# Optimization experiments

Measured on AMD Instinct MI355X. Metric: run time of the kernel, lower is better.

## Reference

```python
"""Two post-norm DeepNorm layers of a conditioned hybrid decoder trunk.

Each layer applies three sub-layers:
  macaron half-step SwiGLU FFN -> parallel-head-group token mixer -> macaron half-step SwiGLU FFN.
Every sub-layer: x <- LayerNorm(alpha * x + w * (1 + gate_c) * f(x * (1 + scale_c) + shift_c)).
The adaLN shift/scale/gate come from the per-sequence conditioning vector c.
The mixer uses ONE combined input projection whose columns are split between two mixers:
  * 8 heads of causal LongNet dilated sliding-window attention with partial rotary
    (branches (128,1), (512,4), (2048,16), merged per position by softmax denominators);
  * 4 heads of HGRN2 gated linear recurrence (state 128x128 per head, layer-dependent
    forget lower bound), evaluated in chunkwise form.
The two head-group outputs are concatenated and passed through ONE output projection.

Inputs:  x (BATCH, SEQ, D_MODEL) f32, c (BATCH, D_MODEL) f32, positions (BATCH, SEQ) int32,
         plus per-layer parameters stacked on a leading DEPTH axis.
Output:  (BATCH, SEQ, D_MODEL)
"""
import jax, jax.numpy as jnp
from jax import lax
import numpy as np

D_MODEL = 1024
BATCH = 8
SEQ = 8192
DEPTH = 2

ATTN_WIDTH = D_MODEL // 2
HGRN_WIDTH = D_MODEL - ATTN_WIDTH
HEAD_DIM = 64
N_ATTN_HEADS = ATTN_WIDTH // HEAD_DIM
HGRN_EXPAND = 128
N_HGRN_HEADS = HGRN_WIDTH // HGRN_EXPAND
HGRN_HEAD_DIM = HGRN_WIDTH // N_HGRN_HEADS
DILATED_CONFIGS = ((128, 1), (512, 4), (2048, 16))
ATTN_BLOCK = 128
ROPE_THETA = 500000.0
ROPE_DIM = HEAD_DIM // 4
HGRN_CHUNK = 64
D_FF = 2816
FFN_RES_WEIGHT = 0.5
DEEPNORM_ALPHA = (2 * DEPTH) ** 0.25
DEEPNORM_BETA = (8 * DEPTH) ** -0.25
LN_EPS = 1e-5
RMS_EPS = 1e-6
N_SUBLAYERS = 3
IN_SPLITS = [int(s) for s in np.cumsum([ATTN_WIDTH] * 3 + [HGRN_WIDTH] * 3)]
IN_COLS = 3 * ATTN_WIDTH + 4 * HGRN_WIDTH


def layer_norm(x, g, b):
    xf = x.astype(jnp.float32)
    mu = jnp.mean(xf, axis=-1, keepdims=True)
    var = jnp.mean(jnp.square(xf - mu), axis=-1, keepdims=True)
    return ((xf - mu) * lax.rsqrt(var + LN_EPS) * g + b).astype(x.dtype)


def modulate(x, shift, scale):
    return x * (1 + scale[:, None, :]) + shift[:, None, :]


def swiglu_ffn(h, w_in, w_out):
    g, u = jnp.split(h @ w_in, 2, axis=-1)
    return (jax.nn.silu(g) * u) @ w_out


def partial_rope(t, pos):
    half = ROPE_DIM // 2
    inv_freq = ROPE_THETA ** (-jnp.arange(half, dtype=jnp.float32) * 2.0 / ROPE_DIM)
    ang = pos.astype(jnp.float32)[:, None, :, None] * inv_freq
    cos = jnp.cos(ang).astype(t.dtype)
    sin = jnp.sin(ang).astype(t.dtype)
    t1, t2, rest = t[..., :half], t[..., half:ROPE_DIM], t[..., ROPE_DIM:]
    return jnp.concatenate([t1 * cos - t2 * sin, t2 * cos + t1 * sin, rest], axis=-1)


def dilated_branch(q, k, v, window, dilation):
    '''Causal dilated sliding window: query t attends to t, t-d, t-2d, ..., t-window.
    Positions are regrouped by residue t mod d, so keys are gathered by stride and the
    pattern becomes a contiguous band of width window/d + 1 along the dilated axis.
    Returns normalised output (B,H,S,hd) and log-sum-exp (B,H,S).'''
    B, H, S, hd = q.shape
    L = S // dilation
    wm = window // dilation
    nb = -(-L // ATTN_BLOCK)
    lp = nb * ATTN_BLOCK

    def res_view(t):
        return t.reshape(B, H, L, dilation, hd).transpose(0, 1, 3, 2, 4)

    qr = jnp.pad(res_view(q), ((0, 0), (0, 0), (0, 0), (0, lp - L), (0, 0)))
    kr = jnp.pad(res_view(k), ((0, 0), (0, 0), (0, 0), (ATTN_BLOCK, lp - L), (0, 0)))
    vr = jnp.pad(res_view(v), ((0, 0), (0, 0), (0, 0), (ATTN_BLOCK, lp - L), (0, 0)))

    def banded(t):
        prev = t[..., :lp, :].reshape(B, H, dilation, nb, ATTN_BLOCK, hd)
        cur = t[..., ATTN_BLOCK:, :].reshape(B, H, dilation, nb, ATTN_BLOCK, hd)
        return jnp.concatenate([prev, cur], axis=-2)

    kb, vb = banded(kr), banded(vr)
    qb = qr.reshape(B, H, dilation, nb, ATTN_BLOCK, hd)
    s = jnp.einsum('bhrnqe,bhrnke->bhrnqk', qb, kb, preferred_element_type=jnp.float32)
    qi = jnp.arange(ATTN_BLOCK)[:, None] + ATTN_BLOCK
    ki = jnp.arange(2 * ATTN_BLOCK)[None, :]
    dist = qi - ki
    key_m = jnp.arange(nb)[:, None, None] * ATTN_BLOCK - ATTN_BLOCK + ki[None]
    mask = (dist >= 0) & (dist <= wm) & (key_m >= 0)
    s = jnp.where(mask, s, -jnp.inf)
    mx = jnp.max(s, axis=-1, keepdims=True)
    p = jnp.exp(s - mx)
    den = jnp.sum(p, axis=-1, keepdims=True)
    o = jnp.einsum('bhrnqk,bhrnke->bhrnqe', p.astype(v.dtype), vb,
                   preferred_element_type=jnp.float32) / den
    lse = (mx + jnp.log(den))[..., 0]
    o = o.reshape(B, H, dilation, lp, hd)[:, :, :, :L].transpose(0, 1, 3, 2, 4).reshape(B, H, S, hd)
    lse = lse.reshape(B, H, dilation, lp)[:, :, :, :L].transpose(0, 1, 3, 2).reshape(B, H, S)
    return o, lse


def dilated_attention(q, k, v):
    outs, lses = zip(*[dilated_branch(q, k, v, w, d) for (w, d) in DILATED_CONFIGS])
    wts = jax.nn.softmax(jnp.stack(lses), axis=0)
    return jnp.sum(jnp.stack(outs) * wts[..., None], axis=0)


def hgrn2_scan(q, k, v, log_f):
    '''Chunkwise gated linear recurrence S_t = diag(f_t) S_{t-1} + k_t v_t^T, o_t = S_t^T q_t.
    q, k, log_f: (B,S,H,dk); v: (B,S,H,dv); all float32. Returns (B,S,H,dv).'''
    B, S, H, dk = q.shape
    dv = v.shape[-1]
    nc = S // HGRN_CHUNK

    def chunks(t):
        return t.reshape(B, nc, HGRN_CHUNK, H, t.shape[-1]).transpose(1, 0, 3, 2, 4)

    causal = jnp.tril(jnp.ones((HGRN_CHUNK, HGRN_CHUNK), dtype=bool))[:, :, None]

    def step(state, inp):
        qc, kc, vc, ac = inp
        b = jnp.cumsum(ac, axis=2)
        decay = jnp.exp(jnp.where(causal, b[:, :, :, None, :] - b[:, :, None, :, :], -jnp.inf))
        attn = jnp.einsum('bhtd,bhsd,bhtsd->bhts', qc, kc, decay)
        o = (jnp.einsum('bhts,bhse->bhte', attn, vc)
             + jnp.einsum('bhtd,bhde->bhte', qc * jnp.exp(b), state))
        b_last = b[:, :, -1:, :]
        state = (jnp.exp(b_last[:, :, 0, :, None]) * state
                 + jnp.einsum('bhsd,bhse->bhde', kc * jnp.exp(b_last - b), vc))
        return state, o

    state0 = jnp.zeros((B, H, dk, dv), jnp.float32)
    _, o = lax.scan(step, state0, (chunks(q), chunks(k), chunks(v), chunks(log_f)))
    return o.transpose(1, 0, 3, 2, 4).reshape(B, S, H, dv)


def hgrn2_mixer(hq, hf, hi, hg, lb, norm_w):
    B, S, _ = hq.shape
    shp = (B, S, N_HGRN_HEADS, HGRN_EXPAND)
    q = jax.nn.silu(hq.astype(jnp.float32)).reshape(shp)
    fp = hf.astype(jnp.float32).reshape(shp)
    log_f = jnp.logaddexp(jnp.log(lb), jnp.log1p(-lb) + jax.nn.log_sigmoid(fp))
    k = (1 - lb) * jax.nn.sigmoid(-fp)
    v = hi.astype(jnp.float32).reshape(B, S, N_HGRN_HEADS, HGRN_HEAD_DIM)
    o = hgrn2_scan(q, k, v, log_f)
    o = o * lax.rsqrt(jnp.mean(jnp.square(o), axis=-1, keepdims=True) + RMS_EPS)
    o = o * norm_w.reshape(N_HGRN_HEADS, HGRN_HEAD_DIM)
    o = o.reshape(B, S, HGRN_WIDTH) * jax.nn.silu(hg.astype(jnp.float32))
    return o.astype(hq.dtype)


def hybrid_mixer(h, pos, w_in, w_out, norm_w, lb):
    B, S, _ = h.shape
    aq, ak, av, hq, hf, hi, hg = jnp.split(h @ w_in, IN_SPLITS, axis=-1)

    def heads(t):
        return t.reshape(B, S, N_ATTN_HEADS, HEAD_DIM).transpose(0, 2, 1, 3)

    q = partial_rope(heads(aq), pos) * (HEAD_DIM ** -0.5)
    k = partial_rope(heads(ak), pos)
    v = heads(av)
    ao = dilated_attention(q, k, v).astype(h.dtype).transpose(0, 2, 1, 3).reshape(B, S, ATTN_WIDTH)
    go = hgrn2_mixer(hq, hf, hi, hg, lb, norm_w)
    return jnp.concatenate([ao, go], axis=-1) @ w_out


def post_norm_update(x, y, gate, g, b, res_weight):
    return layer_norm(DEEPNORM_ALPHA * x + res_weight * (1 + gate[:, None, :]) * y, g, b)


def setup_inputs(seed: int = 0) -> dict:
    key = jax.random.key(seed)
    ks = jax.random.split(key, 16)
    nrm = jax.random.normal
    x = nrm(ks[0], (BATCH, SEQ, D_MODEL), jnp.float32)
    c = nrm(ks[1], (BATCH, D_MODEL), jnp.float32)
    positions = jnp.broadcast_to(jnp.arange(SEQ, dtype=jnp.int32)[None, :], (BATCH, SEQ))
    ln_g = 1.0 + 0.02 * nrm(ks[2], (DEPTH, N_SUBLAYERS, D_MODEL), jnp.float32)
    ln_b = 0.02 * nrm(ks[3], (DEPTH, N_SUBLAYERS, D_MODEL), jnp.float32)
    ada_w = nrm(ks[4], (DEPTH, D_MODEL, N_SUBLAYERS * 3 * D_MODEL), jnp.float32) * (0.1 * D_MODEL ** -0.5)
    ada_b = 0.02 * nrm(ks[5], (DEPTH, N_SUBLAYERS * 3 * D_MODEL), jnp.float32)
    ffn1_w_in = nrm(ks[6], (DEPTH, D_MODEL, 2 * D_FF), jnp.float32) * D_MODEL ** -0.5
    ffn1_w_out = nrm(ks[7], (DEPTH, D_FF, D_MODEL), jnp.float32) * (D_FF ** -0.5 * DEEPNORM_BETA)
    ffn2_w_in = nrm(ks[8], (DEPTH, D_MODEL, 2 * D_FF), jnp.float32) * D_MODEL ** -0.5
    ffn2_w_out = nrm(ks[9], (DEPTH, D_FF, D_MODEL), jnp.float32) * (D_FF ** -0.5 * DEEPNORM_BETA)
    mix_w_in = nrm(ks[10], (DEPTH, D_MODEL, IN_COLS), jnp.float32) * D_MODEL ** -0.5
    mix_w_out = nrm(ks[11], (DEPTH, D_MODEL, D_MODEL), jnp.float32) * (D_MODEL ** -0.5 * DEEPNORM_BETA)
    hgrn_norm_w = 1.0 + 0.02 * nrm(ks[12], (DEPTH, HGRN_WIDTH), jnp.float32)
    hgrn_lb_logits = 0.5 * nrm(ks[13], (DEPTH, HGRN_WIDTH), jnp.float32)
    return {'x': x, 'c': c, 'positions': positions, 'ln_g': ln_g, 'ln_b': ln_b,
            'ada_w': ada_w, 'ada_b': ada_b,
            'ffn1_w_in': ffn1_w_in, 'ffn1_w_out': ffn1_w_out,
            'ffn2_w_in': ffn2_w_in, 'ffn2_w_out': ffn2_w_out,
            'mix_w_in': mix_w_in, 'mix_w_out': mix_w_out,
            'hgrn_norm_w': hgrn_norm_w, 'hgrn_lb_logits': hgrn_lb_logits}


def reference(x, c, positions, ln_g, ln_b, ada_w, ada_b, ffn1_w_in, ffn1_w_out,
              ffn2_w_in, ffn2_w_out, mix_w_in, mix_w_out, hgrn_norm_w, hgrn_lb_logits):
    B = x.shape[0]
    lb_all = jnp.cumsum(jax.nn.softmax(hgrn_lb_logits.astype(jnp.float32), axis=0), axis=0)
    lb_all = lb_all - lb_all[0:1]
    cond = jax.nn.silu(c)
    for l in range(DEPTH):
        ada = (cond @ ada_w[l] + ada_b[l]).reshape(B, N_SUBLAYERS, 3, D_MODEL)
        h = modulate(x, ada[:, 0, 0], ada[:, 0, 1])
        x = post_norm_update(x, swiglu_ffn(h, ffn1_w_in[l], ffn1_w_out[l]), ada[:, 0, 2],
                             ln_g[l, 0], ln_b[l, 0], FFN_RES_WEIGHT)
        h = modulate(x, ada[:, 1, 0], ada[:, 1, 1])
        lb = lb_all[l].reshape(N_HGRN_HEADS, HGRN_EXPAND)
        y = hybrid_mixer(h, positions, mix_w_in[l], mix_w_out[l], hgrn_norm_w[l], lb)
        x = post_norm_update(x, y, ada[:, 1, 2], ln_g[l, 1], ln_b[l, 1], 1.0)
        h = modulate(x, ada[:, 2, 0], ada[:, 2, 1])
        x = post_norm_update(x, swiglu_ffn(h, ffn2_w_in[l], ffn2_w_out[l]), ada[:, 2, 2],
                             ln_g[l, 2], ln_b[l, 2], FFN_RES_WEIGHT)
    return x
```

## Files before the change

### kernel.hip

```cpp
#include <hip/hip_runtime.h>
#include <hip/hip_cooperative_groups.h>
#include <cstdio>
#include <cstdint>
#include <cmath>
namespace cg = cooperative_groups;
namespace pg8 {
#define PG8_LAS __attribute__((address_space(3)))
typedef unsigned short bf16_t;
typedef short bf16x8 __attribute__((ext_vector_type(8)));
typedef float f32x4 __attribute__((ext_vector_type(4)));
typedef unsigned u32x4 __attribute__((ext_vector_type(4)));
constexpr int BM = 256, BK = 64, HALF = 128, HTB = HALF * BK * 2  , STAGE_BYTES = 8 * HTB, NXCD = 8, WGM = 8;

__host__ __device__ __forceinline__ int lds_byte(int r, int c) { const int st = (r >> 4) * 2 + (c >> 5), rr = r & 15, cc = c & 31, ob = rr * 64 + cc * 2; return st * 1024 + (ob ^ (((ob >> 9) & 1) << 5)); }
__host__ __device__ __forceinline__ void stage_rc(int b, int& R, int& C) { const int st = b / 1024, sb = b % 1024, swz = sb ^ (((sb >> 9) & 1) << 5); R = (st >> 1) * 16 + swz / 64; C = (st & 1) * 32 + (swz % 64) / 2; }
__host__ __device__ __forceinline__ int perm32(int rho) { const int n = rho >> 4, i = rho & 15; return 8 * (i >> 2) + 4 * n + (i & 3); }

struct Unit { int pm, pn; };
struct Gemm { const bf16_t* A; const bf16_t* Bt; int M, N, K; };

struct StaticOrder {
    int nM, nN, nwg, G, c;
    __host__ __device__ void init(int M, int N, int G_, int c_) { nM = M / BM; nN = N / BM; nwg = nM * nN; G = G_; c = c_; }
    __host__ __device__ bool next(int i, Unit& u) const {
// ... 206 lines not shown
            if (last && has_next) S.a_ready(nxt);
            if constexpr (SP2) {
            PG8_LDB(B0, 0, 0); PG8_LDB(B1, 0, 1); PG8_SCHED; PG8_LDA(At, 0, 0); PG8_STAGE(PG8_SA(1, 1), a1 + hstep, voffA);
            PG8_WAIT_V(8); PG8_WAIT_L(0); PG8_BAR; PG8_MMA(0, 0, At, B0); PG8_MMA(0, 1, At, B1); PG8_BAR; PG8_SCHED;
            PG8_LDA(At, 0, 1); PG8_STAGE(PG8_SB(0, 0), b2, voffB); PG8_STAGE(PG8_SB(0, 1), b2 + hstep, voffB); PG8_STAGE(PG8_SA(0, 0), a2, voffA);
            PG8_WAIT_V(8); PG8_WAIT_L(0); PG8_BAR; PG8_MMA(1, 0, At, B0); PG8_MMA(1, 1, At, B1); PG8_BAR; PG8_SCHED;
            PG8_LDB(B0, 1, 0); PG8_LDB(B1, 1, 1); PG8_SCHED; PG8_LDA(At, 1, 0); PG8_STAGE(PG8_SA(0, 1), a2 + hstep, voffA);
            PG8_WAIT_V(8); PG8_WAIT_L(0); PG8_BAR; PG8_MMA(0, 0, At, B0); PG8_MMA(0, 1, At, B1); PG8_BAR; PG8_SCHED;
            PG8_LDA(At, 1, 1); PG8_STAGE(PG8_SB(1, 0), b3, voffB); PG8_STAGE(PG8_SB(1, 1), b3 + hstep, voffB); PG8_STAGE(PG8_SA(1, 0), a3, voffA);
            PG8_WAIT_V(8); PG8_WAIT_L(0); PG8_BAR; PG8_MMA(1, 0, At, B0); PG8_MMA(1, 1, At, B1); PG8_BAR; PG8_SCHED;
            } else {
            PG8_LDB(B0, 0, 0); PG8_SCHED; PG8_LDA(At, 0, 0); PG8_STAGE(PG8_SA(1, 1), a1 + hstep, voffA);
            PG8_WAIT_L(8); PG8_BAR; PG8_WAIT_L(0); PG8_MMA(0, 0, At, B0); PG8_BAR; PG8_SCHED;
            PG8_LDB(B1, 0, 1); PG8_STAGE(PG8_SB(0, 0), b2, voffB);
            PG8_BAR; PG8_WAIT_L(0); PG8_MMA(0, 1, At, B1); PG8_BAR;
            PG8_LDA(At, 0, 1); PG8_STAGE(PG8_SA(0, 0), a2, voffA);
            PG8_BAR; PG8_WAIT_L(0); PG8_MMA(1, 0, At, B0); PG8_BAR; PG8_SCHED;
            PG8_STAGE(PG8_SB(0, 1), b2 + hstep, voffB);
            PG8_WAIT_V(6); PG8_BAR; PG8_MMA(1, 1, At, B1); PG8_BAR;
            PG8_LDB(B0, 1, 0); PG8_SCHED; PG8_LDA(At, 1, 0); PG8_STAGE(PG8_SA(0, 1), a2 + hstep, voffA);
            PG8_WAIT_L(8); PG8_BAR; PG8_WAIT_L(0); PG8_MMA(0, 0, At, B0); PG8_BAR; PG8_SCHED;
            PG8_LDB(B1, 1, 1); PG8_STAGE(PG8_SB(1, 0), b3, voffB);
            PG8_BAR; PG8_WAIT_L(0); PG8_MMA(0, 1, At, B1); PG8_BAR;
            PG8_LDA(At, 1, 1); PG8_STAGE(PG8_SA(1, 0), a3, voffA);
            PG8_BAR; PG8_WAIT_L(0); PG8_MMA(1, 0, At, B0); PG8_BAR; PG8_SCHED;
            PG8_STAGE(PG8_SB(1, 1), b3 + hstep, voffB);
            PG8_WAIT_V(6); PG8_BAR; PG8_MMA(1, 1, At, B1); PG8_BAR;
            }
        }
        if constexpr (ALIGN_EPI) { if (wr == 0) PG8_BAR; }
        if constexpr (!Epi::AFTER_DRAIN) { E(acc, cur, wr, wc, fr, fq); S.done(cur); }
        if (!has_next) break;
#pragma unroll
        for (int a = 0; a < 2; ++a)
#pragma unroll
            for (int b = 0; b < 2; ++b)
#pragma unroll
                for (int m = 0; m < 4; ++m)
#pragma unroll
                    for (int n = 0; n < 2; ++n) acc[a][b][m][n] = (f32x4){0.f, 0.f, 0.f, 0.f};
        cur = nxt; cA = nA; cB = nB; ++ui;
        if constexpr (ALIGN_EPI) { if (wr == 1) PG8_BAR; }
    }
    PG8_WAIT_V(0);
    if constexpr (!ALIGN_EPI) { if (wr == 0) PG8_BAR; }
    PG8_BAR;
    if constexpr (Epi::AFTER_DRAIN) { E.fused(acc, cur, wr, wc, fr, fq, lds, wid, lane); S.done(cur); }
#undef PG8_SA
#undef PG8_SB
#undef PG8_STAGE
#undef PG8_LDA
#undef PG8_LDB
#undef PG8_MMA
#undef PG8_WAIT_V
#undef PG8_WAIT_L
#undef PG8_BAR
#undef PG8_SCHED
}
}

#define LAS __attribute__((address_space(3)))
typedef unsigned short bf16;
typedef unsigned v4u __attribute__((ext_vector_type(4)));
typedef unsigned v2u __attribute__((ext_vector_type(2)));
typedef float f32x4 __attribute__((ext_vector_type(4)));
typedef float f32x2v __attribute__((ext_vector_type(2)));
typedef float f32x16 __attribute__((ext_vector_type(16)));
typedef short bf16x8 __attribute__((ext_vector_type(8)));
typedef short s16x4 __attribute__((ext_vector_type(4)));
typedef short v4i16_t __attribute__((ext_vector_type(4)));

constexpr int NB = 8, SEQ = 8192, M = NB * SEQ, D = 1024, FF = 2816, NIN = 3584, NADA = 9216;
constexpr float LN_EPS = 1e-5f, RMS_EPS = 1e-6f, DN_ALPHA = 1.41421356237309515f;
constexpr size_t MiB = 1u << 20;
constexpr size_t WS_ADA = 0, WS_STATS = 1 * MiB, WS_LB = 1 * MiB + 512 * 1024, WS_ROPE = 2 * MiB, WS_HDEC = 6 * MiB, WS_ML = 8 * MiB;
constexpr size_t WS_W = 16 * MiB;
constexpr size_t W_LAYER = 42 * MiB, W_1IN = 0, W_1OUT = 11 * MiB, W_2IN = 11 * MiB + 5632 * 1024, W_2OUT = 22 * MiB + 5632 * 1024, W_MIN = 33 * MiB, W_MOUT = 40 * MiB;
constexpr size_t WS_H = 112 * MiB;
constexpr size_t WS_BIG = 240 * MiB;
constexpr size_t WS_DS = 688 * MiB;
constexpr size_t WS_OP = 816 * MiB;
constexpr size_t WS_END = 944 * MiB;
constexpr size_t SEG = (size_t)65536 * 512;
constexpr int LDS_BYTES = 163840;

__device__ __forceinline__ unsigned f2bf(float f) { unsigned u = __builtin_bit_cast(unsigned, f); return (u + 0x7fffu + ((u >> 16) & 1u)) >> 16; }
__device__ __forceinline__ unsigned pk2(float lo, float hi) { return pg8::cvt_pk_bf16(lo, hi); }
__device__ __forceinline__ float bf2f(unsigned short v) { return __builtin_bit_cast(float, (unsigned)v << 16); }
__device__ __forceinline__ float h2f(unsigned short v) { return (float)__builtin_bit_cast(_Float16, v); }
__device__ __forceinline__ float wave_sum(float v) {
#pragma unroll
    for (int o = 1; o < 64; o <<= 1) v += __shfl_xor(v, o);
    return v;
}
#define LDS_WAIT() asm volatile("s_waitcnt lgkmcnt(0)" ::: "memory")
#define GAS __attribute__((address_space(1)))
template <class T> __device__ __forceinline__ T gld(const void* p) { return *(const GAS T*)p; }
template <class T> __device__ __forceinline__ void gst(void* p, T v) { *(GAS T*)p = v; }

struct Args { const void* in[15]; float* out; unsigned char* ws; float invf[8]; int ph_lo, ph_hi; };

__device__ __forceinline__ void transpose_item(const float* W, int K, int N, bf16* WT, LAS float* scr, int item, int lane, bool swiglu) {
    const int nblk = N / 32, kb = item / nblk, nb = item % nblk, k0 = 64 * kb, n0 = 32 * nb;
    int sc0 = n0;
    if (swiglu) { const int pn = n0 >> 8, w = n0 & 255; sc0 = (w >> 7) * FF + pn * 128 + (w & 127); }
#pragma unroll 8
    for (int i = 0; i < 32; ++i) { const int kk = 2 * i + (lane >> 5); scr[kk * 33 + (lane & 31)] = W[(size_t)(k0 + kk) * N + sc0 + (lane & 31)]; }
    LDS_WAIT();
    const int c = lane & 7;
#pragma unroll
    for (int j = 0; j < 4; ++j) { const int n = (lane >> 3) + 8 * j; const LAS float* s = scr + (8 * c) * 33 + n;
        v4u o; o.x = pk2(s[0 * 33], s[1 * 33]); o.y = pk2(s[2 * 33], s[3 * 33]); o.z = pk2(s[4 * 33], s[5 * 33]); o.w = pk2(s[6 * 33], s[7 * 33]);
        *(v4u*)(WT + (size_t)(n0 + n) * K + k0 + 8 * c) = o; }
    LDS_WAIT();
}

__device__ __forceinline__ void prologue_phase(const Args& a, LAS unsigned char* lds, int tid, int lane, int wave, int G) {
    unsigned char* ws = a.ws;
    const int gw = blockIdx.x * 8 + wave, NGW = G * 8;
    {
        LAS float* scr = (LAS float*)(lds + wave * 16384);
        constexpr int I_FI = 16 * 176, I_FO = 44 * 32, I_MI = 16 * 112, I_MO = 16 * 32, I_L = 2 * I_FI + 2 * I_FO + I_MI + I_MO;
        for (int it = gw; it < 2 * I_L; it += NGW) {
            const int l = it / I_L; int r = it % I_L;
            unsigned char* wl = ws + WS_W + (size_t)l * W_LAYER;
            if (r < I_FI) { transpose_item((const float*)a.in[7] + (size_t)l * D * 2 * FF, D, 2 * FF, (bf16*)(wl + W_1IN), scr, r, lane, true); continue; } r -= I_FI;
            if (r < I_FI) { transpose_item((const float*)a.in[9] + (size_t)l * D * 2 * FF, D, 2 * FF, (bf16*)(wl + W_2IN), scr, r, lane, true); continue; } r -= I_FI;
            if (r < I_FO) { transpose_item((const float*)a.in[8] + (size_t)l * FF * D, FF, D, (bf16*)(wl + W_1OUT), scr, r, lane, false); continue; } r -= I_FO;
            if (r < I_FO) { transpose_item((const float*)a.in[10] + (size_t)l * FF * D, FF, D, (bf16*)(wl + W_2OUT), scr, r, lane, false); continue; } r -= I_FO;
            if (r < I_MI) { transpose_item((const float*)a.in[11] + (size_t)l * D * NIN, D, NIN, (bf16*)(wl + W_MIN), scr, r, lane, false); continue; } r -= I_MI;
            transpose_item((const float*)a.in[12] + (size_t)l * D * D, D, D, (bf16*)(wl + W_MOUT), scr, r, lane, false);
        }
    }
    __syncthreads();
    {
        const float* cin = (const float*)a.in[1]; const float* aw = (const float*)a.in[5]; const float* ab = (const float*)a.in[6];
        float* ada = (float*)(ws + WS_ADA);
        LAS float* red = (LAS float*)lds;
        for (int it = blockIdx.x; it < 512; it += G) {
            const int l = it >> 8, n0 = (it & 255) * 36;
            float acc[8];
#pragma unroll
            for (int b = 0; b < 8; ++b) acc[b] = 0.f;
            if (lane < 36) {
                const float* wp = aw + ((size_t)l * D + wave * 128) * NADA + n0 + lane;
#pragma unroll 8
                for (int k = 0; k < 128; ++k) {
                    const float w = wp[(size_t)k * NADA];
#pragma unroll
                    for (int b = 0; b < 8; ++b) { const float cv = cin[b * D + wave * 128 + k]; acc[b] += cv * __builtin_amdgcn_rcpf(1.f + __expf(-cv)) * w; }
                }
#pragma unroll
                for (int b = 0; b < 8; ++b) red[(wave * 8 + b) * 36 + lane] = acc[b];
            }
            __syncthreads();
            if (tid < 288) { const int b = tid / 36, n = tid % 36; float s = ab[l * NADA + n0 + n];
#pragma unroll
                for (int w = 0; w < 8; ++w) s += red[(w * 8 + b) * 36 + n];
                ada[((size_t)l * 8 + b) * NADA + n0 + n] = s; }
            __syncthreads();
        }
    }
    {
        const float* lg = (const float*)a.in[14]; float* lbv = (float*)(ws + WS_LB);
        const int gt = blockIdx.x * 512 + tid;
        if (gt < 9) ((unsigned*)(ws + WS_LB + 8192))[64 * gt] = 0u;
        if (gt < 512) { const float l0 = lg[gt], l1 = lg[512 + gt]; lbv[gt] = 0.f; lbv[512 + gt] = 1.f / (1.f + __expf(l0 - l1)); }
    }
    {
        const int* pos = (const int*)a.in[2]; float* rope = (float*)(ws + WS_ROPE);
        for (int r = blockIdx.x * 512 + tid; r < M; r += G * 512) {
            const float pf = (float)pos[r];
            f32x4 cv[2], sv[2];
#pragma unroll
            for (int j = 0; j < 8; ++j) {
                const float ang = pf * a.invf[j];
                const double rev = (double)ang * 0.15915494309189535; const float fr = (float)(rev - floor(rev));
                cv[j >> 2][j & 3] = __builtin_amdgcn_cosf(fr); sv[j >> 2][j & 3] = __builtin_amdgcn_sinf(fr);
            }
            *(f32x4*)(rope + (size_t)r * 16) = cv[0]; *(f32x4*)(rope + (size_t)r * 16 + 4) = cv[1];
            *(f32x4*)(rope + (size_t)r * 16 + 8) = sv[0]; *(f32x4*)(rope + (size_t)r * 16 + 12) = sv[1];
        }
    }
}

template <int MODE>
__device__ __forceinline__ void lnmod_phase(const float* src, float* dst, float* stats, bf16* H, const float* lng, const float* lnb, const float* ada_mod  , int lane, int wave, int G) {
    const int gw = blockIdx.x * 8 + wave, NGW = G * 8;
    for (int chunk = gw; chunk < M / 32; chunk += NGW) {
        const int b = chunk >> 8;
        f32x4 g[4], bb[4], sc[4], sh[4];
#pragma unroll
        for (int j = 0; j < 4; ++j) {
            const int c = 4 * lane + 256 * j;
            if (MODE != 0) { g[j] = gld<f32x4>(lng + c); bb[j] = gld<f32x4>(lnb + c); }
            if (MODE != 2) { sh[j] = gld<f32x4>(ada_mod + (size_t)b * NADA + c); sc[j] = gld<f32x4>(ada_mod + (size_t)b * NADA + 1024 + c) + 1.f; }
        }
        f32x4 v[4], nx[4];
        const float* rp = src + (size_t)chunk * 32 * D + 4 * lane;
#pragma unroll
        for (int j = 0; j < 4; ++j) nx[j] = gld<f32x4>(rp + 256 * j);
        for (int i = 0; i < 32; ++i) {
            const int r = chunk * 32 + i;
#pragma unroll
            for (int j = 0; j < 4; ++j) v[j] = nx[j];
            if (i + 1 < 32) {
#pragma unroll
                for (int j = 0; j < 4; ++j) nx[j] = gld<f32x4>(rp + (size_t)(i + 1) * D + 256 * j);
            }
            if (MODE != 0) {
                float s = 0.f;
#pragma unroll
                for (int j = 0; j < 4; ++j) s += (v[j].x + v[j].y) + (v[j].z + v[j].w);
                const float mean = wave_sum(s) * (1.f / D); float s2 = 0.f;
#pragma unroll
                for (int j = 0; j < 4; ++j) { v[j] = v[j] - mean; s2 += (v[j].x * v[j].x + v[j].y * v[j].y) + (v[j].z * v[j].z + v[j].w * v[j].w); }
                const float rstd = 1.f / sqrtf(wave_sum(s2) * (1.f / D) + LN_EPS);
                if (MODE == 1 && lane == 0) gst<f32x2v>(stats + 2 * (size_t)r, (f32x2v){mean, rstd});
#pragma unroll
                for (int j = 0; j < 4; ++j) v[j] = v[j] * rstd * g[j] + bb[j];
            }
            if (MODE == 2) {
#pragma unroll
                for (int j = 0; j < 4; ++j) gst<f32x4>(dst + (size_t)r * D + 4 * lane + 256 * j, v[j]);
            } else {
#pragma unroll
                for (int j = 0; j < 4; ++j) { const f32x4 hv = v[j] * sc[j] + sh[j]; v2u o; o.x = pk2(hv.x, hv.y); o.y = pk2(hv.z, hv.w);
                    gst<v2u>(H + (size_t)r * D + 4 * lane + 256 * j, o); }
            }
        }
    }
}

// ... 7 lines not shown
    if (ui >= nun) return false;
    int uid;
    if (G == 256) { const int x = blockIdx.x & 7, sl = blockIdx.x >> 3; uid = ((x * 8 + (sl >> 2)) << 3) + (sl & 3) * 2 + ui; }
    else { uid = blockIdx.x + ui * G; if (uid >= 512) return false; }
    const int bh = uid >> 3, T0 = (uid & 7) * 1024;
    const int d = br == 0 ? 16 : (br == 1 ? 4 : 1), pj = wave + 8 * jj;
    const int p0 = d == 1 ? 64 * pj : (d == 4 ? 256 * (pj & 3) + (pj >> 2) : pj);
    P.pos0 = T0 + p0; P.d = d; P.brmode = br; P.bar_after = (jj == 1 && br < 2) ? 1 : 0; P.b = bh >> 3; P.head = bh & 7; P.hb = (size_t)bh * SEQ;
    return true;
}
__device__ __forceinline__ void att_block(const bf16x8 (&kf)[4], const bf16x8 (&qf)[4], const bf16x8 (&va)[4], f32x16& o0, f32x16& o1, float& mrun, float& lrun, bool domask, int lo_, int hi_) {
    f32x16 st;
#pragma unroll
    for (int i = 0; i < 16; ++i) st[i] = 0.f;
#pragma unroll
    for (int kk = 0; kk < 4; ++kk) st = __builtin_amdgcn_mfma_f32_32x32x16_bf16(kf[kk], qf[kk], st, 0, 0, 0);
    if (domask) {
        asm volatile("" : "+v"(lo_), "+v"(hi_));
#pragma unroll
        for (int i = 0; i < 16; ++i) { const int ci = (i & 3) + 8 * (i >> 2); st[i] = ((ci - lo_) | (hi_ - ci)) < 0 ? -INFINITY : st[i]; }
    }
    float bmax = -INFINITY;
#pragma unroll
    for (int i = 0; i < 16; ++i) bmax = fmaxf(bmax, st[i]);
    bmax = fmaxf(bmax, __shfl_xor(bmax, 32));
    const float mnew = fmaxf(mrun, bmax);
    float lsum = 0.f;
#pragma unroll
    for (int i = 0; i < 16; ++i) { st[i] = __builtin_amdgcn_exp2f(st[i] - mnew); lsum += st[i]; }
    lsum += __shfl_xor(lsum, 32);
    const float alpha = __builtin_amdgcn_exp2f(mrun - mnew);
    lrun = lrun * alpha + lsum; mrun = mnew;
#pragma unroll
    for (int i = 0; i < 16; ++i) { o0[i] *= alpha; o1[i] *= alpha; }
#pragma unroll
    for (int s = 0; s < 2; ++s) { v4u w; w.x = pk2(st[8 * s], st[8 * s + 1]); w.y = pk2(st[8 * s + 2], st[8 * s + 3]); w.z = pk2(st[8 * s + 4], st[8 * s + 5]); w.w = pk2(st[8 * s + 6], st[8 * s + 7]);
        const bf16x8 pb = __builtin_bit_cast(bf16x8, w);
        o0 = __builtin_amdgcn_mfma_f32_32x32x16_bf16(va[2 * s], pb, o0, 0, 0, 0);
        o1 = __builtin_amdgcn_mfma_f32_32x32x16_bf16(va[2 * s + 1], pb, o1, 0, 0, 0); }
}
__device__ __forceinline__ void att_merge(f32x16& o0, f32x16& o1, float mrun, float lrun, int qpos, int brmode, bf16* OPh, float* MLh, bf16* outp, int h) {
    bf16* op = OPh + (size_t)qpos * 64 + 8 * h;
    if (brmode != 0) {
        const f32x2v mlp = gld<f32x2v>(MLh + 2 * (size_t)qpos);
        v4u pv[4];
#pragma unroll
        for (int g = 0; g < 4; ++g) pv[g] = gld<v4u>(op + 16 * g);
        const float mnew = fmaxf(mrun, mlp.x), ao = __builtin_amdgcn_exp2f(mlp.x - mnew), an = __builtin_amdgcn_exp2f(mrun - mnew);
        lrun = lrun * an + mlp.y * ao; mrun = mnew;
#pragma unroll
        for (int g = 0; g < 4; ++g) {
            const auto rx = __builtin_amdgcn_permlane32_swap(pv[g].x, pv[g].z, false, false);
            const auto ry = __builtin_amdgcn_permlane32_swap(pv[g].y, pv[g].w, false, false);
            const unsigned wa[2] = {rx[0], ry[0]}, wb[2] = {rx[1], ry[1]};
#pragma unroll
            for (int j = 0; j < 2; ++j) {
                const float a0 = __builtin_bit_cast(float, wa[j] << 16), a1 = __builtin_bit_cast(float, wa[j] & 0xffff0000u);
                const float b0 = __builtin_bit_cast(float, wb[j] << 16), b1 = __builtin_bit_cast(float, wb[j] & 0xffff0000u);
                if (g < 2) { o0[8 * g + 2 * j] = o0[8 * g + 2 * j] * an + a0 * ao; o0[8 * g + 2 * j + 1] = o0[8 * g + 2 * j + 1] * an + a1 * ao;
                             o0[8 * g + 4 + 2 * j] = o0[8 * g + 4 + 2 * j] * an + b0 * ao; o0[8 * g + 4 + 2 * j + 1] = o0[8 * g + 4 + 2 * j + 1] * an + b1 * ao; }
                else { const int e = 8 * (g - 2);
                       o1[e + 2 * j] = o1[e + 2 * j] * an + a0 * ao; o1[e + 2 * j + 1] = o1[e + 2 * j + 1] * an + a1 * ao;
                       o1[e + 4 + 2 * j] = o1[e + 4 + 2 * j] * an + b0 * ao; o1[e + 4 + 2 * j + 1] = o1[e + 4 + 2 * j + 1] * an + b1 * ao; }
            }
        }
    }
    float sc = 1.f; bf16* dst = op;
    if (brmode != 2) { if (h == 0) gst<f32x2v>(MLh + 2 * (size_t)qpos, (f32x2v){mrun, lrun}); }
    else { sc = 1.f / lrun; dst = outp + (size_t)qpos * 1024 + 8 * h; }
#pragma unroll
    for (int g = 0; g < 4; ++g) {
        unsigned ax, ay, bx, by;
        if (g < 2) { ax = pk2(o0[8 * g] * sc, o0[8 * g + 1] * sc); ay = pk2(o0[8 * g + 2] * sc, o0[8 * g + 3] * sc); bx = pk2(o0[8 * g + 4] * sc, o0[8 * g + 5] * sc); by = pk2(o0[8 * g + 6] * sc, o0[8 * g + 7] * sc); }
        else { const int e = 8 * (g - 2); ax = pk2(o1[e] * sc, o1[e + 1] * sc); ay = pk2(o1[e + 2] * sc, o1[e + 3] * sc); bx = pk2(o1[e + 4] * sc, o1[e + 5] * sc); by = pk2(o1[e + 6] * sc, o1[e + 7] * sc); }
        const auto rx = __builtin_amdgcn_permlane32_swap(ax, bx, false, false);
        const auto ry = __builtin_amdgcn_permlane32_swap(ay, by, false, false);
        gst<v4u>(dst + 16 * g, (v4u){rx[0], ry[0], rx[1], ry[1]});
    }
}

__device__ __forceinline__ void att_phase(unsigned char* ws, LAS unsigned char* lds, int lane, int wave, int G) {
    const bf16* Qa = (const bf16*)(ws + WS_BIG); const bf16* Ka = Qa + SEG; const bf16* Va = Qa + 2 * SEG;
    float* OP = (float*)(ws + WS_OP); float* ML = (float*)(ws + WS_ML); bf16* MO = (bf16*)(ws + WS_H);
    LAS unsigned char* vlds = lds + wave * 20480;
    const int nun = G == 256 ? 2 : (512 + G - 1) / G;
    const int qc = lane & 31, h = lane >> 5;
    const int i16 = lane & 15, tq = i16 >> 2, tp = i16 & 3, blk = (lane >> 4) & 1;
    LAS const unsigned char* trb = vlds + (4 * h + tq) * VP + (16 * blk) * 2 + 8 * tp;
    bf16x8 qfA[4], qfB[4];
#define ATT_DMA_KV(J, kb, slot) do { _Pragma("unroll") for (int i_ = 0; i_ < 4; ++i_) { const int key_ = 8 * i_ + (lane >> 3); int kp_ = (J).pos0 + (32 * (kb) + key_ - 128) * (J).d; kp_ = kp_ < 0 ? 0 : kp_; \
        __builtin_amdgcn_global_load_lds((const GAS unsigned*)(Ka + ((J).hb + (size_t)kp_) * 64 + (((lane & 7) ^ ((lane >> 3) & 7)) * 8)), (LAS unsigned*)(vlds + (slot) * 4096 + i_ * 1024), 16, 0, 0); \
        __builtin_amdgcn_global_load_lds((const GAS unsigned*)(Va + ((J).hb + (size_t)kp_) * 64 + (lane & 7) * 8), (LAS unsigned*)(vlds + 8192 + (slot) * 4096 + i_ * 1024), 16, 0, 0); } } while (0)
#define ATT_DMA_Q(J, set) do { _Pragma("unroll") for (int i_ = 0; i_ < 4; ++i_) { const int qp_ = (J).pos0 + (32 * (set) + 8 * i_ + (lane >> 3)) * (J).d; \
        __builtin_amdgcn_global_load_lds((const GAS unsigned*)(Qa + ((J).hb + (size_t)qp_) * 64 + (((lane & 7) ^ ((lane >> 3) & 7)) * 8)), (LAS unsigned*)(vlds + 16384 + i_ * 1024), 16, 0, 0); } } while (0)
#define ATT_READ_Q(dst) do { _Pragma("unroll") for (int kk_ = 0; kk_ < 4; ++kk_) dst[kk_] = *(LAS const bf16x8*)(vlds + 16384 + qc * 128 + (((2 * kk_ + h) ^ (qc & 7)) << 4)); } while (0)
    LAS const unsigned char* kfb = vlds + qc * 128;
    AttJob P, N;
    bool have = att_params(0, nun, G, wave, P);
    int sb = 0;
    if (have) { ATT_DMA_KV(P, 0, 0); ATT_DMA_Q(P, 0); asm volatile("s_waitcnt vmcnt(0)" ::: "memory"); ATT_READ_Q(qfA); LDS_WAIT();
                ATT_DMA_Q(P, 1); asm volatile("s_waitcnt vmcnt(0)" ::: "memory"); ATT_READ_Q(qfB); LDS_WAIT(); }
#pragma unroll 1
    for (int q = 0; have; ++q) {
        const bool hn = att_params(q + 1, nun, G, wave, N);
        const int pos0 = P.pos0, d = P.d, brmode = P.brmode;
        bf16* OPh = (bf16*)OP + P.hb * 64; float* MLh = ML + P.hb * 2; bf16* outp = MO + (size_t)P.b * SEQ * 1024 + P.head * 64;
        float mA = -1e30f, lA = 0.f, mB = -1e30f, lB = 0.f;
        f32x16 oA0, oA1, oB0, oB1;
#pragma unroll
        for (int i = 0; i < 16; ++i) { oA0[i] = 0.f; oA1[i] = 0.f; oB0[i] = 0.f; oB1[i] = 0.f; }
        int kminA = 0, kminB = 0;
        { const int t0 = 128 * d - pos0; if (t0 > 0) kminA = (t0 + d - 1) / d; const int t1 = 96 * d - pos0; if (t1 > 0) kminB = (t1 + d - 1) / d; }
        const int mloA = qc > kminA ? qc : kminA, mloB = qc > kminB ? qc : kminB;
#pragma unroll
        for (int kb = 0; kb < 6; ++kb) {
            asm volatile("s_waitcnt vmcnt(0)" ::: "memory");
            if (kb < 5) ATT_DMA_KV(P, kb + 1, sb ^ 1);
            else if (hn) ATT_DMA_KV(N, 0, sb ^ 1);
            if (kb == 3 && hn) ATT_DMA_Q(N, 0);
            bf16x8 kf[4], va[4];
#pragma unroll
            for (int kk = 0; kk < 4; ++kk) kf[kk] = *(LAS const bf16x8*)(kfb + sb * 4096 + (((2 * kk + h) ^ (qc & 7)) << 4));
            LAS const unsigned char* trs = trb + 8192 + sb * 4096;
#pragma unroll
            for (int s = 0; s < 2; ++s) {
                const s16x4 lo0 = vtr(trs + (16 * s) * VP), hi0 = vtr(trs + (16 * s + 8) * VP);
                const s16x4 lo1 = vtr(trs + (16 * s) * VP + 64), hi1 = vtr(trs + (16 * s + 8) * VP + 64);
                va[2 * s] = (bf16x8){lo0[0], lo0[1], lo0[2], lo0[3], hi0[0], hi0[1], hi0[2], hi0[3]};
                va[2 * s + 1] = (bf16x8){lo1[0], lo1[1], lo1[2], lo1[3], hi1[0], hi1[1], hi1[2], hi1[3]};
            }
            if (kb <= 4) {
                att_block(kf, qfA, va, oA0, oA1, mA, lA, kb == 0 || kb == 4 || kminA > 32 * kb, mloA - 4 * h - 32 * kb, qc + 128 - 4 * h - 32 * kb);
                if (kb == 4 && hn) { ATT_READ_Q(qfA); LDS_WAIT(); ATT_DMA_Q(N, 1); }
            }
            if (kb >= 1) {
                att_block(kf, qfB, va, oB0, oB1, mB, lB, kb == 1 || kb == 5 || kminB > 32 * (kb - 1), mloB - 4 * h - 32 * (kb - 1), qc + 128 - 4 * h - 32 * (kb - 1));
                if (kb == 5 && hn) ATT_READ_Q(qfB);
            }
            LDS_WAIT();
            sb ^= 1;
            __builtin_amdgcn_sched_barrier(0);
        }
        att_merge(oA0, oA1, mA, lA, pos0 + qc * d, brmode, OPh, MLh, outp, h);
        att_merge(oB0, oB1, mB, lB, pos0 + (32 + qc) * d, brmode, OPh, MLh, outp, h);
        if (P.bar_after) { asm volatile("s_waitcnt vmcnt(0) lgkmcnt(0)" ::: "memory"); __syncthreads(); __builtin_amdgcn_fence(__ATOMIC_ACQUIRE, "agent"); }
        P = N; have = hn;
    }
#undef ATT_DMA_KV
#undef ATT_DMA_Q
#undef ATT_READ_Q
}

constexpr int RAWP = 272, KTP = 144;
__device__ __forceinline__ void hg_fetch(const bf16* src, int tok0, int hh, int tid, v4u (&r)[2]) {
#pragma unroll
    for (int i = 0; i < 2; ++i) { const int idx = tid + 512 * i, row = idx >> 4, ch = idx & 15;
        r[i] = gld<v4u>(src + (size_t)(tok0 + row) * 512 + hh * 128 + ch * 8); }
}
__device__ __forceinline__ void hg_put(const v4u (&r)[2], LAS unsigned char* dst, int tid) {
#pragma unroll
    for (int i = 0; i < 2; ++i) { const int idx = tid + 512 * i, row = idx >> 4, ch = idx & 15; *(LAS v4u*)(dst + row * RAWP + ch * 16) = r[i]; }
}
__device__ __forceinline__ void hg_job(int job, int& hh, int& tok0) { const int bh = job >> 7, ch = job & 127; hh = bh & 3; tok0 = (bh >> 2) * SEQ + ch * 64; }
__device__ __forceinline__ void hg_decay(LAS const unsigned char* rawF, LAS float* part, float lbc, int c, int j, float (&bc)[16], float (&kv)[16], float& tot, float& bref) {
    float run = 0.f;
#pragma unroll
    for (int i = 0; i < 16; ++i) { const float lf = h2f(*(LAS const unsigned short*)(rawF + (16 * j + i) * RAWP + 2 * c)); kv[i] = 1.f - __expf(lf); run += lf; bc[i] = run; }
    part[j * 128 + c] = run;
    __syncthreads();
    const float p0 = part[c], p1 = part[128 + c], p2 = part[256 + c], p3 = part[384 + c];
    const float pre = j == 0 ? 0.f : (j == 1 ? p0 : (j == 2 ? p0 + p1 : p0 + p1 + p2));
#pragma unroll
    for (int i = 0; i < 16; ++i) bc[i] += pre;
    tot = (p0 + p1) + (p2 + p3); bref = p0 + p1;
}
__device__ __forceinline__ void st16bf(LAS unsigned char* p, const float (&v)[16]) {
    v4u a, b; a.x = pk2(v[0], v[1]); a.y = pk2(v[2], v[3]); a.z = pk2(v[4], v[5]); a.w = pk2(v[6], v[7]);
    b.x = pk2(v[8], v[9]); b.y = pk2(v[10], v[11]); b.z = pk2(v[12], v[13]); b.w = pk2(v[14], v[15]);
    *(LAS v4u*)p = a; *(LAS v4u*)(p + 16) = b;
}

__device__ __forceinline__ void hgrn1_phase(unsigned char* ws, const float* lbl, LAS unsigned char* lds, int tid, int lane, int wave, int G) {
    const bf16* HF = (const bf16*)(ws + WS_BIG) + 4 * SEG; const bf16* HI = (const bf16*)(ws + WS_BIG) + 5 * SEG;
    bf16* DS = (bf16*)(ws + WS_DS); float* HDEC = (float*)(ws + WS_HDEC);
    LAS unsigned char* rawF = lds; LAS unsigned char* rawI = lds + 17408; LAS unsigned char* KT = lds + 34816; LAS unsigned char* VT = KT + 18432; LAS float* part = (LAS float*)(VT + 18432);
    const int c = tid & 127, j = tid >> 7, fr = lane & 15, fq = lane >> 4;
    v4u rF[2], rI[2];
    { int hh0, t0; hg_job(blockIdx.x, hh0, t0); if ((int)blockIdx.x < 4096) { hg_fetch(HF, t0, hh0, tid, rF); hg_fetch(HI, t0, hh0, tid, rI); } }
    for (int job = blockIdx.x; job < 4096; job += G) {
        int hh, tok0; hg_job(job, hh, tok0);
        hg_put(rF, rawF, tid); hg_put(rI, rawI, tid);
        __syncthreads();
        if (job + G < 4096) { int hn, tn; hg_job(job + G, hn, tn); hg_fetch(HF, tn, hn, tid, rF); hg_fetch(HI, tn, hn, tid, rI); }
        float bc[16], kv[16], tot, bref;
        hg_decay(rawF, part, lbl[hh * 128 + c], c, j, bc, kv, tot, bref);
        float tmp[16];
#pragma unroll
        for (int i = 0; i < 16; ++i) tmp[i] = kv[i] * __expf(tot - bc[i]);
        st16bf(KT + c * KTP + j * 32, tmp);
#pragma unroll
        for (int i = 0; i < 16; ++i) tmp[i] = bf2f(*(LAS const unsigned short*)(rawI + (16 * j + i) * RAWP + 2 * c));
        st16bf(VT + c * KTP + j * 32, tmp);
        if (j == 0) gst<float>(HDEC + (size_t)job * 128 + c, __expf(tot));
        __syncthreads();
        bf16x8 af[2];
#pragma unroll
        for (int kk = 0; kk < 2; ++kk) af[kk] = *(LAS const bf16x8*)(KT + (16 * wave + fr) * KTP + (8 * fq + 32 * kk) * 2);
#pragma unroll
        for (int n = 0; n < 8; ++n) {
            f32x4 cacc = (f32x4){0.f, 0.f, 0.f, 0.f};
#pragma unroll
            for (int kk = 0; kk < 2; ++kk) { const bf16x8 bfr = *(LAS const bf16x8*)(VT + (16 * n + fr) * KTP + (8 * fq + 32 * kk) * 2);
                cacc = __builtin_amdgcn_mfma_f32_16x16x32_bf16(af[kk], bfr, cacc, 0, 0, 0); }
            v2u w; w.x = pk2(cacc[0], cacc[1]); w.y = pk2(cacc[2], cacc[3]);
            gst<v2u>(DS + (size_t)job * 16384 + (n * 4 + (wave >> 1)) * 512 + (fr + 16 * (2 * (wave & 1) + (fq >> 1))) * 8 + 4 * (fq & 1), w);
        }
        __syncthreads();
    }
}

__device__ __forceinline__ void hgrn2_phase(unsigned char* ws, int tid, int G) {
    bf16* DS = (bf16*)(ws + WS_DS); const float* HDEC = (const float*)(ws + WS_HDEC);
    for (int gt = blockIdx.x * 512 + tid; gt < 32 * 4096; gt += G * 512) {
        const int bh = gt >> 12, e4 = gt & 4095; const int lin = 4 * e4, dk = 32 * ((lin >> 9) & 3) + 8 * (((lin & 511) >> 3) >> 4) + (lin & 7);
        bf16* p = DS + (size_t)bh * 128 * 16384 + 4 * e4; const float* dp = HDEC + (size_t)bh * 128 * 128 + dk;
        f32x4 s = (f32x4){0.f, 0.f, 0.f, 0.f};
#pragma unroll 1
        for (int c0 = 0; c0 < 128; c0 += 16) {
            v2u w[16]; f32x4 dc[16];
#pragma unroll
            for (int i = 0; i < 16; ++i) { w[i] = gld<v2u>(p + (size_t)(c0 + i) * 16384); dc[i] = gld<f32x4>(dp + (c0 + i) * 128); }
#pragma unroll
            for (int i = 0; i < 16; ++i) {
// ... 244 lines not shown
```

Before: 7.661 ms.

## Load attention Q directly to registers, shrink LDS, batch prologue loads

The attention phase no longer stages Q tiles through LDS with async DMA. Each lane now reads its Q fragments straight from global memory into registers, which cuts the per-wave LDS slice from 20 KB to 16 KB and the total LDS request to 144 KB. The prologue also batches the weight-transpose loads into registers before writing LDS, and precomputes silu(c) once into LDS instead of recomputing it per weight element in the adaLN GEMV. The trade-off is that the direct Q loads are uncoalesced and sit on the critical path, since waits for the KV DMA also cover them.

```diff
diff --git a/kernel.hip b/kernel.hip
--- a/kernel.hip
+++ b/kernel.hip
@@ -312,7 +312,7 @@
 constexpr size_t WS_OP = 816 * MiB;
 constexpr size_t WS_END = 944 * MiB;
 constexpr size_t SEG = (size_t)65536 * 512;
-constexpr int LDS_BYTES = 163840;
+constexpr int LDS_BYTES = 147456;
 
 __device__ __forceinline__ unsigned f2bf(float f) { unsigned u = __builtin_bit_cast(unsigned, f); return (u + 0x7fffu + ((u >> 16) & 1u)) >> 16; }
 __device__ __forceinline__ unsigned pk2(float lo, float hi) { return pg8::cvt_pk_bf16(lo, hi); }
@@ -334,8 +334,11 @@
     const int nblk = N / 32, kb = item / nblk, nb = item % nblk, k0 = 64 * kb, n0 = 32 * nb;
     int sc0 = n0;
     if (swiglu) { const int pn = n0 >> 8, w = n0 & 255; sc0 = (w >> 7) * FF + pn * 128 + (w & 127); }
-#pragma unroll 8
-    for (int i = 0; i < 32; ++i) { const int kk = 2 * i + (lane >> 5); scr[kk * 33 + (lane & 31)] = W[(size_t)(k0 + kk) * N + sc0 + (lane & 31)]; }
+    float wv[32];
+#pragma unroll
+    for (int i = 0; i < 32; ++i) wv[i] = W[(size_t)(k0 + 2 * i + (lane >> 5)) * N + sc0 + (lane & 31)];
+#pragma unroll
+    for (int i = 0; i < 32; ++i) scr[(2 * i + (lane >> 5)) * 33 + (lane & 31)] = wv[i];
     LDS_WAIT();
     const int c = lane & 7;
 #pragma unroll
@@ -367,6 +370,9 @@
         const float* cin = (const float*)a.in[1]; const float* aw = (const float*)a.in[5]; const float* ab = (const float*)a.in[6];
         float* ada = (float*)(ws + WS_ADA);
         LAS float* red = (LAS float*)lds;
+        LAS float* cond = (LAS float*)(lds + 16384);
+        for (int i = tid; i < 8 * D; i += 512) { const float cv = cin[i]; cond[i] = cv * __builtin_amdgcn_rcpf(1.f + __expf(-cv)); }
+        __syncthreads();
         for (int it = blockIdx.x; it < 512; it += G) {
             const int l = it >> 8, n0 = (it & 255) * 36;
             float acc[8];
@@ -374,11 +380,16 @@
             for (int b = 0; b < 8; ++b) acc[b] = 0.f;
             if (lane < 36) {
                 const float* wp = aw + ((size_t)l * D + wave * 128) * NADA + n0 + lane;
-#pragma unroll 8
-                for (int k = 0; k < 128; ++k) {
-                    const float w = wp[(size_t)k * NADA];
-#pragma unroll
-                    for (int b = 0; b < 8; ++b) { const float cv = cin[b * D + wave * 128 + k]; acc[b] += cv * __builtin_amdgcn_rcpf(1.f + __expf(-cv)) * w; }
+#pragma unroll 1
+                for (int k0 = 0; k0 < 128; k0 += 32) {
+                    float w[32];
+#pragma unroll
+                    for (int k = 0; k < 32; ++k) w[k] = wp[(size_t)(k0 + k) * NADA];
+#pragma unroll
+                    for (int k = 0; k < 32; ++k) {
+#pragma unroll
+                        for (int b = 0; b < 8; ++b) acc[b] += cond[b * D + wave * 128 + k0 + k] * w[k];
+                    }
                 }
 #pragma unroll
                 for (int b = 0; b < 8; ++b) red[(wave * 8 + b) * 36 + lane] = acc[b];
@@ -552,7 +563,7 @@
 __device__ __forceinline__ void att_phase(unsigned char* ws, LAS unsigned char* lds, int lane, int wave, int G) {
     const bf16* Qa = (const bf16*)(ws + WS_BIG); const bf16* Ka = Qa + SEG; const bf16* Va = Qa + 2 * SEG;
     float* OP = (float*)(ws + WS_OP); float* ML = (float*)(ws + WS_ML); bf16* MO = (bf16*)(ws + WS_H);
-    LAS unsigned char* vlds = lds + wave * 20480;
+    LAS unsigned char* vlds = lds + wave * 16384;
     const int nun = G == 256 ? 2 : (512 + G - 1) / G;
     const int qc = lane & 31, h = lane >> 5;
     const int i16 = lane & 15, tq = i16 >> 2, tp = i16 & 3, blk = (lane >> 4) & 1;
@@ -561,15 +572,12 @@
 #define ATT_DMA_KV(J, kb, slot) do { _Pragma("unroll") for (int i_ = 0; i_ < 4; ++i_) { const int key_ = 8 * i_ + (lane >> 3); int kp_ = (J).pos0 + (32 * (kb) + key_ - 128) * (J).d; kp_ = kp_ < 0 ? 0 : kp_; \
         __builtin_amdgcn_global_load_lds((const GAS unsigned*)(Ka + ((J).hb + (size_t)kp_) * 64 + (((lane & 7) ^ ((lane >> 3) & 7)) * 8)), (LAS unsigned*)(vlds + (slot) * 4096 + i_ * 1024), 16, 0, 0); \
         __builtin_amdgcn_global_load_lds((const GAS unsigned*)(Va + ((J).hb + (size_t)kp_) * 64 + (lane & 7) * 8), (LAS unsigned*)(vlds + 8192 + (slot) * 4096 + i_ * 1024), 16, 0, 0); } } while (0)
-#define ATT_DMA_Q(J, set) do { _Pragma("unroll") for (int i_ = 0; i_ < 4; ++i_) { const int qp_ = (J).pos0 + (32 * (set) + 8 * i_ + (lane >> 3)) * (J).d; \
-        __builtin_amdgcn_global_load_lds((const GAS unsigned*)(Qa + ((J).hb + (size_t)qp_) * 64 + (((lane & 7) ^ ((lane >> 3) & 7)) * 8)), (LAS unsigned*)(vlds + 16384 + i_ * 1024), 16, 0, 0); } } while (0)
-#define ATT_READ_Q(dst) do { _Pragma("unroll") for (int kk_ = 0; kk_ < 4; ++kk_) dst[kk_] = *(LAS const bf16x8*)(vlds + 16384 + qc * 128 + (((2 * kk_ + h) ^ (qc & 7)) << 4)); } while (0)
+#define ATT_LOAD_Q(dst, J, set) do { const int qp_ = (J).pos0 + (32 * (set) + qc) * (J).d; _Pragma("unroll") for (int kk_ = 0; kk_ < 4; ++kk_) dst[kk_] = gld<bf16x8>(Qa + ((J).hb + (size_t)qp_) * 64 + 8 * h + 16 * kk_); } while (0)
     LAS const unsigned char* kfb = vlds + qc * 128;
     AttJob P, N;
     bool have = att_params(0, nun, G, wave, P);
     int sb = 0;
-    if (have) { ATT_DMA_KV(P, 0, 0); ATT_DMA_Q(P, 0); asm volatile("s_waitcnt vmcnt(0)" ::: "memory"); ATT_READ_Q(qfA); LDS_WAIT();
-                ATT_DMA_Q(P, 1); asm volatile("s_waitcnt vmcnt(0)" ::: "memory"); ATT_READ_Q(qfB); LDS_WAIT(); }
+    if (have) { ATT_DMA_KV(P, 0, 0); ATT_LOAD_Q(qfA, P, 0); ATT_LOAD_Q(qfB, P, 1); }
 #pragma unroll 1
     for (int q = 0; have; ++q) {
         const bool hn = att_params(q + 1, nun, G, wave, N);
@@ -587,7 +595,6 @@
             asm volatile("s_waitcnt vmcnt(0)" ::: "memory");
             if (kb < 5) ATT_DMA_KV(P, kb + 1, sb ^ 1);
             else if (hn) ATT_DMA_KV(N, 0, sb ^ 1);
-            if (kb == 3 && hn) ATT_DMA_Q(N, 0);
             bf16x8 kf[4], va[4];
 #pragma unroll
             for (int kk = 0; kk < 4; ++kk) kf[kk] = *(LAS const bf16x8*)(kfb + sb * 4096 + (((2 * kk + h) ^ (qc & 7)) << 4));
@@ -601,11 +608,11 @@
             }
             if (kb <= 4) {
                 att_block(kf, qfA, va, oA0, oA1, mA, lA, kb == 0 || kb == 4 || kminA > 32 * kb, mloA - 4 * h - 32 * kb, qc + 128 - 4 * h - 32 * kb);
-                if (kb == 4 && hn) { ATT_READ_Q(qfA); LDS_WAIT(); ATT_DMA_Q(N, 1); }
+                if (kb == 4 && hn) ATT_LOAD_Q(qfA, N, 0);
             }
             if (kb >= 1) {
                 att_block(kf, qfB, va, oB0, oB1, mB, lB, kb == 1 || kb == 5 || kminB > 32 * (kb - 1), mloB - 4 * h - 32 * (kb - 1), qc + 128 - 4 * h - 32 * (kb - 1));
-                if (kb == 5 && hn) ATT_READ_Q(qfB);
+                if (kb == 5 && hn) ATT_LOAD_Q(qfB, N, 1);
             }
             LDS_WAIT();
             sb ^= 1;
@@ -617,8 +624,7 @@
         P = N; have = hn;
     }
 #undef ATT_DMA_KV
-#undef ATT_DMA_Q
-#undef ATT_READ_Q
+#undef ATT_LOAD_Q
 }
 
 constexpr int RAWP = 272, KTP = 144;
```

Measured after the change: 7.592 ms. About the same (-0.9%).
